# Optimization experiments

Hardware: AMD Instinct MI355X
Metric: run time of the kernel (lower is better)

## Reference

```python
"""Hybrid bidirectional encoder trunk: 2 layers over a 2-D token grid (row = t // GRID_W, col = t % GRID_W).

Each layer:  x += 0.5*SwiGLU(RMSNorm(x));  x += Mixer(RMSNorm(x));  x += 0.5*SwiGLU(RMSNorm(x))
  even layer Mixer: one combined projection -> [A: global GQA with qk-RMSNorm + 2-D axial rotary |
                     B: windowed (+-128) GQA with 1-D rotary and per-head sink logit] -> concat -> out proj
  odd  layer Mixer: 2-D neighbourhood attention (min(8,ROWS) x 16 clamped window, learned 2-D relative bias)
Final RMSNorm.
Input  x: (BATCH, SEQ, D_MODEL) float32.  Output: (BATCH, SEQ, D_MODEL).
"""
import jax, jax.numpy as jnp
from jax import lax
import numpy as np

D_MODEL = 1024
BATCH = 1
SEQ = 16384
DEPTH = 2

HEAD_DIM = 64
A_HEADS = 8
A_KV = 2
B_HEADS = 8
B_KV = 2
C_HEADS = 16
D_FF = 2816
GRID_W = 64
Q_BLOCK = 128
WINDOW = 128
NA_KH = 8
NA_KW = 16
ROPE_THETA = 10000.0
EPS = 1e-6
EVEN_IN = (A_HEADS + 2 * A_KV + B_HEADS + 2 * B_KV) * HEAD_DIM
EVEN_OUT = (A_HEADS + B_HEADS) * HEAD_DIM
ODD_IN = 3 * C_HEADS * HEAD_DIM
ODD_OUT = C_HEADS * HEAD_DIM
NEG_INF = -1e30


def rms_norm(x, g):
    xf = x.astype(jnp.float32)
    y = xf * lax.rsqrt(jnp.mean(xf * xf, axis=-1, keepdims=True) + EPS)
    return (y * g.astype(jnp.float32)).astype(x.dtype)


def swiglu(h, w_gate, w_up, w_down):
    return (jax.nn.silu(h @ w_gate) * (h @ w_up)) @ w_down


def rope_cos_sin(pos, dim):
    inv = ROPE_THETA ** (-jnp.arange(0, dim, 2, dtype=jnp.float32) / dim)
    ang = pos.astype(jnp.float32)[:, None] * inv[None, :]
    return jnp.cos(ang), jnp.sin(ang)


def apply_rope(x, cos, sin):
    half = x.shape[-1] // 2
    c = cos[None, :, None, :].astype(x.dtype)
    s = sin[None, :, None, :].astype(x.dtype)
    x1, x2 = x[..., :half], x[..., half:]
    return jnp.concatenate([x1 * c - x2 * s, x1 * s + x2 * c], axis=-1)


def apply_axial_rope(x, cos_r, sin_r, cos_c, sin_c):
    half = x.shape[-1] // 2
    return jnp.concatenate([apply_rope(x[..., :half], cos_r, sin_r),
                            apply_rope(x[..., half:], cos_c, sin_c)], axis=-1)


def global_gqa(q, k, v):
    bsz, s_len, h, d = q.shape
    kv = k.shape[2]
    g = h // kv
    nb = s_len // Q_BLOCK
    scale = HEAD_DIM ** -0.5
    qb = q.reshape(bsz, nb, Q_BLOCK, kv, g, d).transpose(1, 0, 2, 3, 4, 5)

    def block(qi):
        s = jnp.einsum('bqkgd,bskd->bkgqs', qi, k, preferred_element_type=jnp.float32) * scale
        p = jax.nn.softmax(s, axis=-1).astype(v.dtype)
        return jnp.einsum('bkgqs,bskd->bqkgd', p, v)

    o = lax.map(block, qb)
    return o.transpose(1, 0, 2, 3, 4, 5).reshape(bsz, s_len, h * d)


def windowed_gqa_sink(q, k, v, sink):
    bsz, s_len, h, d = q.shape
    kv = k.shape[2]
    g = h // kv
    nb = s_len // Q_BLOCK
    scale = HEAD_DIM ** -0.5
    qb = q.reshape(bsz, nb, Q_BLOCK, kv, g, d)
    pad = ((0, 0), (Q_BLOCK, Q_BLOCK), (0, 0), (0, 0))
    kb = jnp.pad(k, pad).reshape(bsz, nb + 2, Q_BLOCK, kv, d)
    vb = jnp.pad(v, pad).reshape(bsz, nb + 2, Q_BLOCK, kv, d)
    k_slab = jnp.concatenate([kb[:, :-2], kb[:, 1:-1], kb[:, 2:]], axis=2)
    v_slab = jnp.concatenate([vb[:, :-2], vb[:, 1:-1], vb[:, 2:]], axis=2)
    s = jnp.einsum('bnqkgd,bnskd->bnkgqs', qb, k_slab, preferred_element_type=jnp.float32) * scale
    blk = jnp.arange(nb)[:, None, None] * Q_BLOCK
    qpos = blk + jnp.arange(Q_BLOCK)[None, :, None]
    kpos = blk - Q_BLOCK + jnp.arange(3 * Q_BLOCK)[None, None, :]
    valid = (jnp.abs(qpos - kpos) <= WINDOW) & (kpos >= 0) & (kpos < s_len)
    s = jnp.where(valid[None, :, None, None], s, NEG_INF)
    sk = sink.astype(jnp.float32).reshape(kv, g)[None, None, :, :, None]
    m = jnp.maximum(jnp.max(s, axis=-1), sk)
    p = jnp.exp(s - m[..., None])
    denom = jnp.sum(p, axis=-1) + jnp.exp(sk - m)
    p = (p / denom[..., None]).astype(v.dtype)
    o = jnp.einsum('bnkgqs,bnskd->bnqkgd', p, v_slab)
    return o.reshape(bsz, s_len, h * d)


def neighbourhood_attention(q, k, v, rel_bias, rows):
    bsz, s_len, h, d = q.shape
    kh = min(NA_KH, rows)
    kw = NA_KW
    scale = HEAD_DIM ** -0.5
    qg = q.reshape(bsz, rows, GRID_W, h, d)
    kg = k.reshape(bsz, rows, GRID_W, h, d)
    vg = v.reshape(bsz, rows, GRID_W, h, d)
    cols = jnp.arange(GRID_W)
    col_start = jnp.clip(cols - kw // 2, 0, GRID_W - kw)
    col_idx = col_start[:, None] + jnp.arange(kw)[None, :]
    col_bias_idx = col_idx - cols[:, None] + (NA_KW - 1)

    def row_fn(args):
        q_r, r = args
        rs = jnp.clip(r - kh // 2, 0, rows - kh)
        k_rows = lax.dynamic_slice_in_dim(kg, rs, kh, axis=1)
        v_rows = lax.dynamic_slice_in_dim(vg, rs, kh, axis=1)
        k_win = k_rows[:, :, col_idx]
        v_win = v_rows[:, :, col_idx]
        row_bias_idx = rs + jnp.arange(kh) - r + (NA_KH - 1)
        bias = rel_bias[:, row_bias_idx[:, None, None], col_bias_idx[None, :, :]]
        s = jnp.einsum('bchd,bacwhd->bhcaw', q_r, k_win, preferred_element_type=jnp.float32) * scale
        s = s + bias.transpose(0, 2, 1, 3)[None].astype(jnp.float32)
        p = jax.nn.softmax(s.reshape(bsz, h, GRID_W, kh * kw), axis=-1)
        p = p.reshape(s.shape).astype(v.dtype)
        return jnp.einsum('bhcaw,bacwhd->bchd', p, v_win)

    o = lax.map(row_fn, (qg.transpose(1, 0, 2, 3, 4), jnp.arange(rows)))
    return o.transpose(1, 0, 2, 3, 4).reshape(bsz, s_len, h * d)


def even_mixer(h, w_in, q_gain, k_gain, sink, w_out, rope1, rope_axial):
    bsz, s_len, _ = h.shape
    proj = h @ w_in
    sizes = [A_HEADS * HEAD_DIM, A_KV * HEAD_DIM, A_KV * HEAD_DIM,
             B_HEADS * HEAD_DIM, B_KV * HEAD_DIM, B_KV * HEAD_DIM]
    cuts = list(np.cumsum(sizes)[:-1])
    qa, ka, va, qb, kb, vb = jnp.split(proj, cuts, axis=-1)
    hd = lambda t: t.reshape(bsz, s_len, -1, HEAD_DIM)
    qa, ka, va, qb, kb, vb = map(hd, (qa, ka, va, qb, kb, vb))
    qa = apply_axial_rope(rms_norm(qa, q_gain), *rope_axial)
    ka = apply_axial_rope(rms_norm(ka, k_gain), *rope_axial)
    oa = global_gqa(qa, ka, va)
    qb = apply_rope(qb, *rope1)
    kb = apply_rope(kb, *rope1)
    ob = windowed_gqa_sink(qb, kb, vb, sink)
    return jnp.concatenate([oa, ob], axis=-1) @ w_out


def odd_mixer(h, w_qkv, rel_bias, w_out, rows):
    bsz, s_len, _ = h.shape
    q, k, v = jnp.split(h @ w_qkv, 3, axis=-1)
    q = q.reshape(bsz, s_len, C_HEADS, HEAD_DIM)
    k = k.reshape(bsz, s_len, C_HEADS, HEAD_DIM)
    v = v.reshape(bsz, s_len, C_HEADS, HEAD_DIM)
    return neighbourhood_attention(q, k, v, rel_bias, rows) @ w_out


def setup_inputs(seed: int = 0) -> dict:
    key = jax.random.key(seed)
    ks = iter(jax.random.split(key, 32))
    f32 = jnp.float32
    n_even = (DEPTH + 1) // 2
    n_odd = DEPTH // 2

    def w(shape, fan_in):
        return jax.random.normal(next(ks), shape, f32) * (fan_in ** -0.5)

    def gain(shape):
        return 1.0 + 0.1 * jax.random.normal(next(ks), shape, f32)

    return {
        "x": jax.random.normal(next(ks), (BATCH, SEQ, D_MODEL), f32),
        "ffn1_norm": gain((DEPTH, D_MODEL)),
        "ffn1_w_gate": w((DEPTH, D_MODEL, D_FF), D_MODEL),
        "ffn1_w_up": w((DEPTH, D_MODEL, D_FF), D_MODEL),
        "ffn1_w_down": w((DEPTH, D_FF, D_MODEL), D_FF),
        "mix_norm": gain((DEPTH, D_MODEL)),
        "ffn2_norm": gain((DEPTH, D_MODEL)),
        "ffn2_w_gate": w((DEPTH, D_MODEL, D_FF), D_MODEL),
        "ffn2_w_up": w((DEPTH, D_MODEL, D_FF), D_MODEL),
        "ffn2_w_down": w((DEPTH, D_FF, D_MODEL), D_FF),
        "even_w_in": w((n_even, D_MODEL, EVEN_IN), D_MODEL),
        "a_q_norm": gain((n_even, HEAD_DIM)),
        "a_k_norm": gain((n_even, HEAD_DIM)),
        "b_sink": 0.5 * jax.random.normal(next(ks), (n_even, B_HEADS), f32),
        "even_w_out": w((n_even, EVEN_OUT, D_MODEL), EVEN_OUT),
        "odd_w_qkv": w((n_odd, D_MODEL, ODD_IN), D_MODEL),
        "c_rel_bias": 0.1 * jax.random.normal(next(ks), (n_odd, C_HEADS, 2 * NA_KH - 1, 2 * NA_KW - 1), f32),
        "odd_w_out": w((n_odd, ODD_OUT, D_MODEL), ODD_OUT),
        "final_norm": gain((D_MODEL,)),
    }


def reference(x, ffn1_norm, ffn1_w_gate, ffn1_w_up, ffn1_w_down, mix_norm,
              ffn2_norm, ffn2_w_gate, ffn2_w_up, ffn2_w_down,
              even_w_in, a_q_norm, a_k_norm, b_sink, even_w_out,
              odd_w_qkv, c_rel_bias, odd_w_out, final_norm):
    s_len = x.shape[1]
    rows = s_len // GRID_W
    pos = jnp.arange(s_len)
    rope1 = rope_cos_sin(pos, HEAD_DIM)
    cos_r, sin_r = rope_cos_sin(pos // GRID_W, HEAD_DIM // 2)
    cos_c, sin_c = rope_cos_sin(pos % GRID_W, HEAD_DIM // 2)
    rope_axial = (cos_r, sin_r, cos_c, sin_c)
    for layer in range(DEPTH):
        i = layer // 2
        h = rms_norm(x, ffn1_norm[layer])
        x = x + 0.5 * swiglu(h, ffn1_w_gate[layer], ffn1_w_up[layer], ffn1_w_down[layer])
        h = rms_norm(x, mix_norm[layer])
        if layer % 2 == 0:
            x = x + even_mixer(h, even_w_in[i], a_q_norm[i], a_k_norm[i], b_sink[i],
                               even_w_out[i], rope1, rope_axial)
        else:
            x = x + odd_mixer(h, odd_w_qkv[i], c_rel_bias[i], odd_w_out[i], rows)
        h = rms_norm(x, ffn2_norm[layer])
        x = x + 0.5 * swiglu(h, ffn2_w_gate[layer], ffn2_w_up[layer], ffn2_w_down[layer])
    return rms_norm(x, final_norm)
```

## Files before the change

kernel.hip:

```cpp
#include <hip/hip_runtime.h>
#include <hip/hip_cooperative_groups.h>
#include <hip/hip_bf16.h>
#include <cstdio>
#include <cstdint>
#include <cmath>
namespace cg = cooperative_groups;

constexpr int SEQ = 16384, DMODEL = 1024, DFF = 2816, NGU = 2 * DFF;
constexpr float RMS_EPS = 1e-6f;
constexpr float LOG2E = 1.4426950408889634f;
constexpr float QSCALE = 0.125f * 1.4426950408889634f;

namespace pg8 {
#define PG8_LAS __attribute__((address_space(3)))
typedef unsigned short bf16_t;
typedef short bf16x8 __attribute__((ext_vector_type(8)));
typedef float f32x4 __attribute__((ext_vector_type(4)));
typedef unsigned u32x4 __attribute__((ext_vector_type(4)));
#define WT_RSRC(base) __builtin_amdgcn_make_buffer_rsrc((void*)(base), 0, 0x7fffffff, 0x00020000)
#define WT_STORE16(rsrc, byteoff, v) __builtin_amdgcn_raw_buffer_store_b128((v), (rsrc), (int)(byteoff), 0, 16)
constexpr int BM = 256, BK = 64, HALF = 128, HTB = HALF * BK * 2  , STAGE_BYTES = 8 * HTB, NXCD = 8, WGM = 8;

__host__ __device__ __forceinline__ int lds_byte(int r, int c) { const int st = (r >> 4) * 2 + (c >> 5), rr = r & 15, cc = c & 31, ob = rr * 64 + cc * 2; return st * 1024 + (ob ^ (((ob >> 9) & 1) << 5)); }
__host__ __device__ __forceinline__ void stage_rc(int b, int& R, int& C) { const int st = b / 1024, sb = b % 1024, swz = sb ^ (((sb >> 9) & 1) << 5); R = (st >> 1) * 16 + swz / 64; C = (st & 1) * 32 + (swz % 64) / 2; }
// ... 49 lines not shown
};
template <bool F32IN> struct EpiRes {
    static constexpr bool PERM = true, AFTER_DRAIN = false, HAS_PRE = false, IS_FINAL = false;
    const float* in_f32; bf16_t* xb; u64* sqa; float alpha;
    __device__ __forceinline__ void finish(const f32x4& v0, const f32x4& v1, unsigned off, float& ss) const {
        u32x4 w; w.x = cvt_pk_bf16(v0[0], v0[1]); w.y = cvt_pk_bf16(v0[2], v0[3]); w.z = cvt_pk_bf16(v1[0], v1[1]); w.w = cvt_pk_bf16(v1[2], v1[3]);
        WT_STORE16(WT_RSRC(xb), off * 2u, w);
        ss += ((v0[0] * v0[0] + v0[1] * v0[1]) + (v0[2] * v0[2] + v0[3] * v0[3])) + ((v1[0] * v1[0] + v1[1] * v1[1]) + (v1[2] * v1[2] + v1[3] * v1[3]));
    }
    __device__ __forceinline__ void operator()(const f32x4 (&acc)[2][2][4][2], const Unit& u, int wr, int wc, int fr, int fq) const {
        const unsigned row0 = u.pm * BM + wr * 64 + fr, col0 = u.pn * BM + wc * 32 + 8 * fq;
        if constexpr (F32IN) {
#pragma unroll
            for (int ai = 0; ai < 2; ++ai)
#pragma unroll
                for (int mp = 0; mp < 2; ++mp) {
                    f32x4 o[2][2][2];
#pragma unroll
                    for (int mm = 0; mm < 2; ++mm)
#pragma unroll
                        for (int bj = 0; bj < 2; ++bj) { const unsigned off = (row0 + ai * HALF + (2 * mp + mm) * 16) * 1024u + col0 + bj * HALF;
                            o[mm][bj][0] = *(const f32x4*)(in_f32 + off); o[mm][bj][1] = *(const f32x4*)(in_f32 + (off + 4u)); }
#pragma unroll
                    for (int mm = 0; mm < 2; ++mm) { const int m = 2 * mp + mm; const unsigned row = row0 + ai * HALF + m * 16; float ss = 0.f;
#pragma unroll
                        for (int bj = 0; bj < 2; ++bj) finish(o[mm][bj][0] + acc[ai][bj][m][0] * alpha, o[mm][bj][1] + acc[ai][bj][m][1] * alpha, row * 1024u + col0 + bj * HALF, ss);
                        ss += __shfl_xor(ss, 16); ss += __shfl_xor(ss, 32);
                        if (fq == 0) atomicAdd(sqa + row, (u64)(ss * 1048576.f)); }
                    __builtin_amdgcn_sched_barrier(0);
                }
        } else {
            u32x4 t[2][4][2];
#pragma unroll
            for (int ai = 0; ai < 2; ++ai)
#pragma unroll
                for (int m = 0; m < 4; ++m)
#pragma unroll
                    for (int bj = 0; bj < 2; ++bj) t[ai][m][bj] = *(const u32x4*)(xb + ((row0 + ai * HALF + m * 16) * 1024u + col0 + bj * HALF));
            __builtin_amdgcn_sched_barrier(0);
#pragma unroll
            for (int ai = 0; ai < 2; ++ai) {
#pragma unroll
                for (int m = 0; m < 4; ++m) { const unsigned row = row0 + ai * HALF + m * 16; float ss = 0.f;
#pragma unroll
                    for (int bj = 0; bj < 2; ++bj) { const u32x4 w0 = t[ai][m][bj];
                        const f32x4 o0 = {__builtin_bit_cast(float, w0.x << 16), __builtin_bit_cast(float, w0.x & 0xffff0000u), __builtin_bit_cast(float, w0.y << 16), __builtin_bit_cast(float, w0.y & 0xffff0000u)};
                        const f32x4 o1 = {__builtin_bit_cast(float, w0.z << 16), __builtin_bit_cast(float, w0.z & 0xffff0000u), __builtin_bit_cast(float, w0.w << 16), __builtin_bit_cast(float, w0.w & 0xffff0000u)};
                        finish(o0 + acc[ai][bj][m][0] * alpha, o1 + acc[ai][bj][m][1] * alpha, row * 1024u + col0 + bj * HALF, ss); }
                    ss += __shfl_xor(ss, 16); ss += __shfl_xor(ss, 32);
                    if (fq == 0) atomicAdd(sqa + row, (u64)(ss * 1048576.f)); }
                __builtin_amdgcn_sched_barrier(0);
            }
        }
    }
};
struct EpiFinal {
    static constexpr bool PERM = true, AFTER_DRAIN = false, HAS_PRE = false, IS_FINAL = true;
    const bf16_t* xb; float* out; u64* sqa; unsigned* cnt; const float* gain; float alpha;
    __device__ __forceinline__ void fin(f32x4 (&acc)[2][2][4][2], const Unit& u, int tid, int wr, int wc, int fr, int fq) const {
        const unsigned row0 = u.pm * BM + wr * 64 + fr, col0 = u.pn * BM + wc * 32 + 8 * fq;
        {
            u32x4 t[2][4][2];
#pragma unroll
            for (int ai = 0; ai < 2; ++ai)
#pragma unroll
                for (int m = 0; m < 4; ++m)
#pragma unroll
                    for (int bj = 0; bj < 2; ++bj) t[ai][m][bj] = *(const u32x4*)(xb + ((row0 + ai * HALF + m * 16) * 1024u + col0 + bj * HALF));
            __builtin_amdgcn_sched_barrier(0);
#pragma unroll
            for (int ai = 0; ai < 2; ++ai)
#pragma unroll
                for (int m = 0; m < 4; ++m) { const unsigned row = row0 + ai * HALF + m * 16; float ss = 0.f;
#pragma unroll
                    for (int bj = 0; bj < 2; ++bj) { const u32x4 w0 = t[ai][m][bj];
                        const f32x4 o0 = {__builtin_bit_cast(float, w0.x << 16), __builtin_bit_cast(float, w0.x & 0xffff0000u), __builtin_bit_cast(float, w0.y << 16), __builtin_bit_cast(float, w0.y & 0xffff0000u)};
                        const f32x4 o1 = {__builtin_bit_cast(float, w0.z << 16), __builtin_bit_cast(float, w0.z & 0xffff0000u), __builtin_bit_cast(float, w0.w << 16), __builtin_bit_cast(float, w0.w & 0xffff0000u)};
                        const f32x4 v0 = o0 + acc[ai][bj][m][0] * alpha, v1 = o1 + acc[ai][bj][m][1] * alpha;
                        acc[ai][bj][m][0] = v0; acc[ai][bj][m][1] = v1;
                        ss += ((v0[0] * v0[0] + v0[1] * v0[1]) + (v0[2] * v0[2] + v0[3] * v0[3])) + ((v1[0] * v1[0] + v1[1] * v1[1]) + (v1[2] * v1[2] + v1[3] * v1[3])); }
                    ss += __shfl_xor(ss, 16); ss += __shfl_xor(ss, 32);
                    if (fq == 0) atomicAdd(sqa + row, (u64)(ss * 1048576.f)); }
        }
        asm volatile("s_waitcnt vmcnt(0)" ::: "memory");
        __builtin_amdgcn_s_barrier();
        unsigned* cw = cnt + 64 * u.pm;
        if (tid == 0) (void)__hip_atomic_fetch_add(cw, 1u, __ATOMIC_RELAXED, __HIP_MEMORY_SCOPE_AGENT);
        if (tid < 64) {
            unsigned sp = 0;
            while ((unsigned)__builtin_amdgcn_readfirstlane(__hip_atomic_load(cw, __ATOMIC_RELAXED, __HIP_MEMORY_SCOPE_AGENT)) < 4u) { __builtin_amdgcn_s_sleep(1); if (++sp > (1u << 20)) break; }
            __builtin_amdgcn_fence(__ATOMIC_ACQUIRE, "agent");
            asm volatile("s_waitcnt vmcnt(0)" ::: "memory");
        }
        asm volatile("" ::: "memory"); __builtin_amdgcn_s_barrier(); asm volatile("" ::: "memory");
        f32x4 gv[2][2];
#pragma unroll
        for (int bj = 0; bj < 2; ++bj) { gv[bj][0] = *(const f32x4*)(gain + col0 + bj * HALF); gv[bj][1] = *(const f32x4*)(gain + col0 + bj * HALF + 4); }
#pragma unroll
        for (int ai = 0; ai < 2; ++ai)
#pragma unroll
            for (int m = 0; m < 4; ++m) { const unsigned row = row0 + ai * HALF + m * 16;
                const u64 tot = __hip_atomic_load(sqa + row, __ATOMIC_RELAXED, __HIP_MEMORY_SCOPE_AGENT);
                const float sc = __builtin_amdgcn_rsqf((float)tot * (1.f / (1048576.f * 1024.f)) + 1e-6f);
#pragma unroll
                for (int bj = 0; bj < 2; ++bj) { const unsigned off = row * 1024u + col0 + bj * HALF;
                    *(f32x4*)(out + off) = acc[ai][bj][m][0] * sc * gv[bj][0]; *(f32x4*)(out + (off + 4u)) = acc[ai][bj][m][1] * sc * gv[bj][1]; } }
// ... 414 lines not shown
#endif
#ifndef REP_ATT_E
#define REP_ATT_E 1
#endif
#ifndef REP_ATT_O
#define REP_ATT_O 1
#endif
#ifndef REP_GU
#define REP_GU 1
#endif
#ifndef REP_PROJ
#define REP_PROJ 1
#endif
constexpr int LDS_BYTES = 135168;
static_assert(attn_body::ATTN_LDS_TOTAL <= 131072, "attention LDS inside the ring");

constexpr size_t SZ_WGU = (size_t)NGU * DMODEL * 2, SZ_WD = (size_t)DMODEL * DFF * 2;
constexpr size_t WS_WGU = 0;
constexpr size_t WS_WD = WS_WGU + 4 * SZ_WGU;
constexpr size_t WS_WIN = WS_WD + 4 * SZ_WD;
constexpr size_t WS_WOE = WS_WIN + (size_t)1536 * 1024 * 2;
constexpr size_t WS_WQKV = WS_WOE + (size_t)1024 * 1024 * 2;
constexpr size_t WS_WOO = WS_WQKV + (size_t)3072 * 1024 * 2;
constexpr size_t WS_XB = WS_WOO + (size_t)1024 * 1024 * 2;
constexpr size_t WS_PART = WS_XB + (size_t)SEQ * DMODEL * 2;
constexpr size_t WS_U = WS_PART + (size_t)SEQ * 16 * 4;
constexpr size_t WS_PROJ = WS_U, WS_O = WS_U + (size_t)SEQ * 3072 * 2, WS_END = WS_O + (size_t)SEQ * 1024 * 2;
static_assert(WS_END <= 268435456 && WS_U % 256 == 0, "d_ws map");

struct Args { const float* in[19]; float* out; unsigned char* ws; };
typedef unsigned long long u64;
__device__ __forceinline__ u64 ldptr(LAS u64* PT, int i) { const u64 v = PT[i]; const unsigned lo = __builtin_amdgcn_readfirstlane((unsigned)v), hi = __builtin_amdgcn_readfirstlane((unsigned)(v >> 32)); return ((u64)hi << 32) | lo; }

__device__ __forceinline__ unsigned f2bf(float f) { unsigned u = __builtin_bit_cast(unsigned, f); return (u + 0x7fffu + ((u >> 16) & 1u)) >> 16; }
__device__ __forceinline__ unsigned pk2(float lo, float hi) { return f2bf(lo) | (f2bf(hi) << 16); }
__device__ __forceinline__ float bf2f(unsigned short b) { return __builtin_bit_cast(float, (unsigned)b << 16); }
#define LDS_WAIT() asm volatile("s_waitcnt lgkmcnt(0)" ::: "memory")
__device__ __forceinline__ float wave_sum(float v) {
#pragma unroll
    for (int o = 1; o < 64; o <<= 1) v += __shfl_xor(v, o);
    return v;
}
__device__ __forceinline__ void transpose_item(const float* W, int K, int N, bf16* WT, const float* gain, int mode, LAS float* scr, int item, int lane) {
    const int nblk = N / 32, kb = item / nblk, nb = item % nblk, k0 = 64 * kb, n0 = 32 * nb;
    {
        const int kk8 = lane >> 3, seg = lane & 7;
        f32x4 w[8]; float gk[8];
#pragma unroll
        for (int i = 0; i < 8; ++i) { w[i] = __builtin_nontemporal_load((const GAS f32x4*)(W + (size_t)(k0 + 8 * i + kk8) * N + n0 + 4 * seg)); gk[i] = gain ? gain[k0 + 8 * i + kk8] : 1.f; }
#pragma unroll
        for (int i = 0; i < 8; ++i) { LAS float* d = scr + (8 * i + kk8) * 33 + 4 * seg; const f32x4 v = w[i] * gk[i]; d[0] = v.x; d[1] = v.y; d[2] = v.z; d[3] = v.w; }
    }
    LDS_WAIT(); asm volatile("" ::: "memory");
    const int d0 = (mode == 0) ? n0 : ((n0 >> 7) * 256 + (n0 & 127) + (mode == 2 ? 128 : 0));
    const auto wrs = __builtin_amdgcn_make_buffer_rsrc((void*)WT, 0, 0x7fffffff, 0x00020000);
    const int c = lane & 7;
#pragma unroll
    for (int j = 0; j < 4; ++j) { const int n = (lane >> 3) + 8 * j; const LAS float* s = scr + (8 * c) * 33 + n;
        v4u o; o.x = pk2(s[0 * 33], s[1 * 33]); o.y = pk2(s[2 * 33], s[3 * 33]); o.z = pk2(s[4 * 33], s[5 * 33]); o.w = pk2(s[6 * 33], s[7 * 33]);
        __builtin_amdgcn_raw_buffer_store_b128(o, wrs, (int)((((unsigned)(d0 + n)) * (unsigned)K + k0 + 8 * c) * 2u), 0, 16); }
    LDS_WAIT(); asm volatile("" ::: "memory");
}

__device__ __forceinline__ void cs_of(float ang, float& c, float& s) {
    double t = (double)ang * 0.15915494309189535; t -= __builtin_rint(t); const float r = (float)t;
    c = __builtin_amdgcn_cosf(r); s = __builtin_amdgcn_sinf(r);
}

#define P_IN(i) ((const float*)(const GAS float*)ldptr(PT, (i)))
#define P_WSB(off) ((bf16*)(GAS bf16*)(ldptr(PT, 20) + (off)))
__device__ __forceinline__ void conv_weights(LAS u64* PT, LAS unsigned char* ldsl, const unsigned mask, const int worker, const int nworkers, const int wave, const int lane) {
    LAS float* scr = (LAS float*)(ldsl + wave * 16384);
    bf16* WGU = P_WSB(WS_WGU); bf16* WD = P_WSB(WS_WD);
    constexpr int I_G = 16 * 88, I_D = 44 * 32, I_IN = 16 * 48, I_O = 16 * 32, I_QKV = 16 * 96;
    for (int it = worker; ; it += nworkers) {
        int r = it;
#define CONV_ENTRY(bit, cnt, call) if (mask & (1u << (bit))) { if (r < (cnt)) { call; continue; } r -= (cnt); }
#define FFN_ITEMS(f_, L_, GI, WG, WU, WDN) { const size_t wo = (size_t)(L_) * DMODEL * DFF; \
            CONV_ENTRY(3 * (f_) + 0, I_G, transpose_item(P_IN(WG) + wo, DMODEL, DFF, WGU + (size_t)(f_) * NGU * DMODEL, P_IN(GI) + (L_) * DMODEL, 1, scr, r, lane)) \
            CONV_ENTRY(3 * (f_) + 1, I_G, transpose_item(P_IN(WU) + wo, DMODEL, DFF, WGU + (size_t)(f_) * NGU * DMODEL, P_IN(GI) + (L_) * DMODEL, 2, scr, r, lane)) \
            CONV_ENTRY(3 * (f_) + 2, I_D, transpose_item(P_IN(WDN) + wo, DFF, DMODEL, WD + (size_t)(f_) * DMODEL * DFF, nullptr, 0, scr, r, lane)) }
        FFN_ITEMS(0, 0, 1, 2, 3, 4)
        FFN_ITEMS(1, 0, 6, 7, 8, 9)
        FFN_ITEMS(2, 1, 1, 2, 3, 4)
        FFN_ITEMS(3, 1, 6, 7, 8, 9)
#undef FFN_ITEMS
        CONV_ENTRY(12, I_IN, transpose_item(P_IN(10), DMODEL, 1536, P_WSB(WS_WIN), P_IN(5), 0, scr, r, lane))
        CONV_ENTRY(13, I_O, transpose_item(P_IN(14), DMODEL, DMODEL, P_WSB(WS_WOE), nullptr, 0, scr, r, lane))
        CONV_ENTRY(14, I_QKV, transpose_item(P_IN(15), DMODEL, 3072, P_WSB(WS_WQKV), P_IN(5) + DMODEL, 0, scr, r, lane))
        CONV_ENTRY(15, I_O, transpose_item(P_IN(17), DMODEL, DMODEL, P_WSB(WS_WOO), nullptr, 0, scr, r, lane))
#undef CONV_ENTRY
        break;
    }
}
#undef P_IN
#undef P_WSB
__device__ __forceinline__ void conv_in_tail(LAS u64* PT, LAS unsigned char* ldsl, const unsigned mask, const int nwg, const int G, const int bx, const int wave, const int lane) {
    const int rem = nwg % G, first = rem;
    if (bx >= first) conv_weights(PT, ldsl, mask, (bx - first) * NWAVES + wave, (G - first) * NWAVES, wave, lane);
}
#define RLX_AGENT __ATOMIC_RELAXED, __HIP_MEMORY_SCOPE_AGENT
#define XB_TMO      128
#define XB_XCNT(j)  (256  + 64 * (j))
#define XB_XSUB(j)  (1280 + 64 * (j))
#define XB_XGEN(j)  (2304 + 64 * (j))
#define XB_TOP      3328
#define XB_TOPGEN   3392
#define XCD_BAR_WORDS 3456
#define XB_SPIN_CAP (1u << 18)

__device__ __forceinline__ unsigned xb_ld(unsigned* p)              { return __hip_atomic_load(p, __ATOMIC_RELAXED, __HIP_MEMORY_SCOPE_AGENT); }
__device__ __forceinline__ unsigned xb_add(unsigned* p, unsigned v) { return __hip_atomic_fetch_add(p, v, __ATOMIC_RELAXED, __HIP_MEMORY_SCOPE_AGENT); }
__device__ __forceinline__ unsigned xb_xcc_id() { return (unsigned)__builtin_amdgcn_s_getreg((3 << 11) | 20) & 0xFu; }
#define XB_SPIN(cond, bar) do { unsigned _sp = 0; while (cond) { __builtin_amdgcn_s_sleep(1); \
    if ((++_sp & 255u) == 0u) { if (xb_ld(&(bar)[XB_TMO])) break; if (_sp > XB_SPIN_CAP) { atomicAdd(&(bar)[XB_TMO], 1u); break; } } } } while (0)

struct XcdBarrier {
    unsigned* bar; unsigned x;
    volatile LAS unsigned* st;
};

__device__ __forceinline__ XcdBarrier xcd_barrier_post(unsigned* bar, volatile LAS unsigned* st) {
    XcdBarrier b; b.bar = bar; b.x = xb_xcc_id(); b.st = st;
    if (threadIdx.x == 0) (void)xb_add(&bar[XB_XCNT(b.x)], 1u);
    return b;
}
__device__ __forceinline__ void xcd_barrier_complete(unsigned* bar, unsigned x, unsigned& nloc, unsigned& nx) {
    const unsigned G = gridDim.x * gridDim.y * gridDim.z;
    unsigned sum, cnt, mine, sp = 0u;
    for (;;) {
        sum = 0u; cnt = 0u; mine = 0u;
#pragma unroll
        for (unsigned j = 0; j < 16; ++j) { const unsigned c = xb_ld(&bar[XB_XCNT(j)]); sum += c; cnt += (c > 0u) ? 1u : 0u; mine = (j == x) ? c : mine; }
        if (sum == G) break;
        __builtin_amdgcn_s_sleep(1);
        if ((++sp & 255u) == 0u) { if (xb_ld(&bar[XB_TMO])) break; if (sp > XB_SPIN_CAP) { atomicAdd(&bar[XB_TMO], 1u); break; } }
    }
    nloc = mine > 0u ? mine : 1u; nx = cnt > 0u ? cnt : 1u;
}

__device__ __forceinline__ void xcd_barrier(const XcdBarrier& b) {
    asm volatile("s_waitcnt vmcnt(0)" ::: "memory");
    __syncthreads();
    if (threadIdx.x == 0) {
        unsigned* bar = b.bar;
        __builtin_amdgcn_s_waitcnt(0);
        unsigned nloc = b.st[0], nx = b.st[1];
        if (nloc == 0u) { xcd_barrier_complete(bar, b.x, nloc, nx); b.st[0] = nloc; b.st[1] = nx; }
        const unsigned old = xb_add(&bar[XB_XSUB(b.x)], 1u);
        const unsigned gen = old / nloc;
        if (old + 1u == (gen + 1u) * nloc) {
            __builtin_amdgcn_fence(__ATOMIC_RELEASE, "agent");
            asm volatile("s_waitcnt vmcnt(0)" ::: "memory");
            const unsigned og = xb_add(&bar[XB_TOP], 1u);
            const unsigned tg = og / nx;
            if (og + 1u == (tg + 1u) * nx) xb_add(&bar[XB_TOPGEN], 1u);
            else XB_SPIN(xb_ld(&bar[XB_TOPGEN]) == tg, bar);
            __builtin_amdgcn_fence(__ATOMIC_ACQUIRE, "agent");
            xb_add(&bar[XB_XGEN(b.x)], 1u);
            asm volatile("s_waitcnt vmcnt(0)" ::: "memory");
        } else {
            XB_SPIN(xb_ld(&bar[XB_XGEN(b.x)]) == gen, bar);
            __builtin_amdgcn_fence(__ATOMIC_ACQUIRE, "agent");
            asm volatile("s_waitcnt vmcnt(0)" ::: "memory");
        }
    }
    __syncthreads();
}

constexpr size_t WS_BAR = WS_PART + 512 * 1024;
__global__ void __launch_bounds__(NWAVES * 64, 2) fwd_megakernel(Args args) {
    extern __shared__ __attribute__((aligned(16))) unsigned char lds[];
    cg::grid_group grid = cg::this_grid();
    LAS unsigned char* ldsl = (LAS unsigned char*)lds;
#define FRESH() int tid = threadIdx.x; asm volatile("" : "+v"(tid)); int G = gridDim.x, bx = blockIdx.x; asm volatile("" : "+s"(G), "+s"(bx)); \
    const int lane = tid & 63, wave = __builtin_amdgcn_readfirstlane(tid >> 6); const int gw = bx * NWAVES + wave, NGW = G * NWAVES; (void)lane; (void)gw; (void)NGW;
    LAS u64* PT = (LAS u64*)(ldsl + 131072);
    if (threadIdx.x == 0) {
#pragma unroll
        for (int i = 0; i < 19; ++i) PT[i] = (u64)args.in[i];
        PT[19] = (u64)args.out; PT[20] = (u64)args.ws;
        ((volatile LAS unsigned*)(ldsl + 131072 + 256))[0] = 0u; ((volatile LAS unsigned*)(ldsl + 131072 + 256))[1] = 0u;
    }
    __syncthreads();
    int par = 0;
#define P_IN(i) ((const float*)(const GAS float*)ldptr(PT, (i)))
#define P_OUT ((float*)(GAS float*)ldptr(PT, 19))
#define P_WSB(off) ((bf16*)(GAS bf16*)(ldptr(PT, 20) + (off)))
#define P_SUMQ ((u64*)(GAS u64*)(ldptr(PT, 20) + WS_PART))

#ifndef NO_P0
    {
        FRESH();
        bf16* XB = P_WSB(WS_XB); u64* SUMQ = P_SUMQ;
        for (int rep = 0; rep < REP_P0; ++rep) {
        conv_weights(PT, ldsl, 0x0003u, gw, NGW, wave, lane);
        if (bx == 0) { unsigned* bw = (unsigned*)(GAS unsigned*)(ldptr(PT, 20) + WS_BAR); for (int i = tid; i < XCD_BAR_WORDS + 64 * 64; i += NWAVES * 64) bw[i] = 0u; }
        const float* x = P_IN(0); const auto xrs = __builtin_amdgcn_make_buffer_rsrc((void*)XB, 0, 0x7fffffff, 0x00020000);
        for (int m0 = gw; m0 < SEQ; m0 += 2 * NGW) {
            f32x4 v[2][4]; float s[2];
#pragma unroll
            for (int q = 0; q < 2; ++q) { const int m = m0 + q * NGW; const GAS f32x4* xr = (const GAS f32x4*)(x + (size_t)(m < SEQ ? m : m0) * DMODEL) + lane;
#pragma unroll
                for (int j = 0; j < 4; ++j) v[q][j] = xr[64 * j]; }
#pragma unroll
            for (int q = 0; q < 2; ++q) { const int m = m0 + q * NGW; s[q] = 0.f;
#pragma unroll
                for (int j = 0; j < 4; ++j) s[q] += (v[q][j].x * v[q][j].x + v[q][j].y * v[q][j].y) + (v[q][j].z * v[q][j].z + v[q][j].w * v[q][j].w);
                s[q] = wave_sum(s[q]);
                if (m < SEQ) {
#pragma unroll
                    for (int j = 0; j < 4; ++j) { typedef unsigned v2u __attribute__((ext_vector_type(2))); const v2u w2 = {pk2(v[q][j].x, v[q][j].y), pk2(v[q][j].z, v[q][j].w)};
                        __builtin_amdgcn_raw_buffer_store_b64(w2, xrs, (int)(((unsigned)m * DMODEL + 256u * j + 4u * lane) * 2u), 0, 16); }
                    if (lane == 0) { SUMQ[m] = (unsigned long long)(s[q] * 1048576.f); SUMQ[SEQ + m] = 0ull; }
                } }
        }
        }
    }
    grid.sync();
    { XcdBarrier b0 = xcd_barrier_post((unsigned*)(GAS unsigned*)(ldptr(PT, 20) + WS_BAR), (volatile LAS unsigned*)(ldsl + 131072 + 256)); (void)b0; }
#define GRID_BAR() do { XcdBarrier b_; b_.bar = (unsigned*)(GAS unsigned*)(ldptr(PT, 20) + WS_BAR); b_.x = xb_xcc_id(); b_.st = (volatile LAS unsigned*)(ldsl + 131072 + 256); xcd_barrier(b_); } while (0)
#endif

#pragma unroll 1
    for (int L = 0; L < 2; ++L) {
#pragma unroll 1
        for (int h2 = 0; h2 < 2; ++h2) {
            const int f = 2 * L + h2;
#ifndef NO_GU
            {
                FRESH();
                u64* SUMQ = P_SUMQ; pg8::Gemm g{P_WSB(WS_XB), P_WSB(WS_WGU) + (size_t)f * NGU * DMODEL, SEQ, NGU, DMODEL}; pg8::StaticOrder S; S.init(SEQ, NGU, G, bx);
                pg8::EpiGU E{P_WSB(WS_U), SUMQ + par * SEQ, SUMQ + (par ^ 1) * SEQ};
                for (int rep = 0; rep < ((f == 0) ? REP_GU : 1); ++rep)
                pg8::gemm_phase<pg8::EpiGU, pg8::StaticOrder, true, true>(ldsl, g, S, E);
                { const unsigned cm = (f == 0) ? 0x301Cu : (f == 1) ? 0x02C0u : (f == 2) ? 0xCC00u : 0u; if (cm) conv_in_tail(PT, ldsl, cm, (SEQ / 256) * (NGU / 256), G, bx, wave, lane); }
            }
#endif
            GRID_BAR();
#ifndef NO_DOWN
            {
                FRESH();
                u64* SUMQ = P_SUMQ; pg8::Gemm g{P_WSB(WS_U), P_WSB(WS_WD) + (size_t)f * DMODEL * DFF, SEQ, DMODEL, DFF}; pg8::StaticOrder S; S.init(SEQ, DMODEL, G, bx);
                if (f == 0) { pg8::EpiRes<true> E{P_IN(0), P_WSB(WS_XB), SUMQ + (par ^ 1) * SEQ, 0.5f}; pg8::gemm_phase<pg8::EpiRes<true>, pg8::StaticOrder, true, true>(ldsl, g, S, E); }
                else if (f == 3) { pg8::EpiFinal E{P_WSB(WS_XB), P_OUT, SUMQ + (par ^ 1) * SEQ, (unsigned*)(GAS unsigned*)(ldptr(PT, 20) + WS_BAR) + XCD_BAR_WORDS, P_IN(18), 0.5f};
                    pg8::gemm_phase<pg8::EpiFinal, pg8::StaticOrder, true, true>(ldsl, g, S, E); }
                else { pg8::EpiRes<false> E{nullptr, P_WSB(WS_XB), SUMQ + (par ^ 1) * SEQ, 0.5f}; pg8::gemm_phase<pg8::EpiRes<false>, pg8::StaticOrder, true, true>(ldsl, g, S, E); }
                par ^= 1;
            }
#endif
            if (f == 3) break;
            GRID_BAR();
            if (h2 == 1) continue;
            const int NPROJ = (L == 0) ? 1536 : 3072;
#ifndef NO_PROJ
            {
                FRESH();
                u64* SUMQ = P_SUMQ; pg8::Gemm g{P_WSB(WS_XB), (L == 0) ? P_WSB(WS_WIN) : P_WSB(WS_WQKV), SEQ, NPROJ, DMODEL}; pg8::StaticOrder S; S.init(SEQ, NPROJ, G, bx);
                pg8::EpiProj E{P_WSB(WS_PROJ), (unsigned)NPROJ, SUMQ + par * SEQ, SUMQ + (par ^ 1) * SEQ, (L == 0) ? 0 : 1024, QSCALE};
                for (int rep = 0; rep < REP_PROJ; ++rep)
                pg8::gemm_phase<pg8::EpiProj, pg8::StaticOrder, true, true>(ldsl, g, S, E);
                if (L == 0) conv_in_tail(PT, ldsl, 0x0120u, (SEQ / 256) * (1536 / 256), G, bx, wave, lane);
            }
#endif
            GRID_BAR();
            if (L == 0) {
#ifndef NO_POST
                {
                FRESH();
                const int seg = lane & 7, ts = lane >> 3;
                const float* pq = P_IN(11); const float* pk = P_IN(12); bf16* PROJ = P_WSB(WS_PROJ);
                float i32[8], i64[8], gq[8], gk[8];
#pragma unroll
                for (int j = 0; j < 8; ++j) {
                    i32[j] = (float)::exp2(-(double)(8 * (seg & 1) + j) * (2.0 / 32.0) * 13.287712379549449);
                    i64[j] = (float)::exp2(-(double)(8 * (seg & 3) + j) * (2.0 / 64.0) * 13.287712379549449);
                    gq[j] = pq[8 * seg + j]; gk[j] = pk[8 * seg + j]; }
                const auto prs = __builtin_amdgcn_make_buffer_rsrc((void*)PROJ, 0, 0x7fffffff, 0x00020000);
                for (int grp = gw; grp < SEQ / 8; grp += NGW) {
                    const int tok = grp * 8 + ts;
                    GAS v4u* row = (GAS v4u*)(PROJ + (size_t)tok * 1536) + seg;
                    v4u ra[10], rb[10];
#pragma unroll
                    for (int i = 0; i < 10; ++i) { ra[i] = row[8 * i]; rb[i] = row[96 + 8 * i]; }
                    float ca[8], sa[8], cb[8], sb[8];
                    const float pa = (float)((seg < 4) ? (tok >> 6) : (tok & 63)), pb = (float)tok;
#pragma unroll
                    for (int j = 0; j < 8; ++j) { cs_of(pa * i32[j], ca[j], sa[j]); cs_of(pb * i64[j], cb[j], sb[j]); }
#pragma unroll
                    for (int i = 0; i < 10; ++i) {
                        {
                            float v[8]; const v4u w = ra[i];
                            v[0] = __builtin_bit_cast(float, w.x << 16); v[1] = __builtin_bit_cast(float, w.x & 0xffff0000u); v[2] = __builtin_bit_cast(float, w.y << 16); v[3] = __builtin_bit_cast(float, w.y & 0xffff0000u);
                            v[4] = __builtin_bit_cast(float, w.z << 16); v[5] = __builtin_bit_cast(float, w.z & 0xffff0000u); v[6] = __builtin_bit_cast(float, w.w << 16); v[7] = __builtin_bit_cast(float, w.w & 0xffff0000u);
                            float ss = ((v[0] * v[0] + v[1] * v[1]) + (v[2] * v[2] + v[3] * v[3])) + ((v[4] * v[4] + v[5] * v[5]) + (v[6] * v[6] + v[7] * v[7]));
                            ss += __shfl_xor(ss, 1); ss += __shfl_xor(ss, 2); ss += __shfl_xor(ss, 4);
                            const float rs = __builtin_amdgcn_rsqf(ss * (1.f / 64.f) + RMS_EPS) * ((i < 8) ? QSCALE : 1.f);
                            float o[8];
#pragma unroll
                            for (int j = 0; j < 8; ++j) { const float nv = v[j] * rs * ((i < 8) ? gq[j] : gk[j]); const float pr = __shfl_xor(nv, 2);
                                o[j] = (seg & 2) ? (pr * sa[j] + nv * ca[j]) : (nv * ca[j] - pr * sa[j]); }
                            v4u r; r.x = pk2(o[0], o[1]); r.y = pk2(o[2], o[3]); r.z = pk2(o[4], o[5]); r.w = pk2(o[6], o[7]);
                            __builtin_amdgcn_raw_buffer_store_b128(r, prs, (int)(((unsigned)tok * 1536u + 64u * i + 8u * seg) * 2u), 0, 16);
                        }
                        {
                            float v[8]; const v4u w = rb[i];
                            v[0] = __builtin_bit_cast(float, w.x << 16); v[1] = __builtin_bit_cast(float, w.x & 0xffff0000u); v[2] = __builtin_bit_cast(float, w.y << 16); v[3] = __builtin_bit_cast(float, w.y & 0xffff0000u);
                            v[4] = __builtin_bit_cast(float, w.z << 16); v[5] = __builtin_bit_cast(float, w.z & 0xffff0000u); v[6] = __builtin_bit_cast(float, w.w << 16); v[7] = __builtin_bit_cast(float, w.w & 0xffff0000u);
                            const float qs = (i < 8) ? QSCALE : 1.f;
                            float o[8];
#pragma unroll
                            for (int j = 0; j < 8; ++j) { const float nv = v[j] * qs; const float pr = __shfl_xor(nv, 4);
                                o[j] = (seg & 4) ? (pr * sb[j] + nv * cb[j]) : (nv * cb[j] - pr * sb[j]); }
                            v4u r; r.x = pk2(o[0], o[1]); r.y = pk2(o[2], o[3]); r.z = pk2(o[4], o[5]); r.w = pk2(o[6], o[7]);
                            __builtin_amdgcn_raw_buffer_store_b128(r, prs, (int)(((unsigned)tok * 1536u + 768u + 64u * i + 8u * seg) * 2u), 0, 16);
                        }
                    }
                }
                }
                GRID_BAR();
#endif
                FRESH();
                {
                const attn_body::bf16* P = (const attn_body::bf16*)P_WSB(WS_PROJ); attn_body::bf16* O = (attn_body::bf16*)P_WSB(WS_O);
#define EVEN_KV(u_, kc_, vc_, t0_) { const int uu_ = (u_) & 511, h_ = uu_ & 7, qb_ = uu_ >> 3, kvh_ = h_ >> 2; \
                    if ((u_) < 512) { kc_ = 512 + kvh_ * 64; vc_ = 640 + kvh_ * 64; t0_ = 0; } else { kc_ = 1280 + kvh_ * 64; vc_ = 1408 + kvh_ * 64; t0_ = min(max(qb_ * 4 - 2, 0), 248); } }
                bool pre = false;
                for (int u = bx; u < 1024; u += G) {
                    const int uu = u & 511, h = uu & 7, qb = uu >> 3;
                    int kc, vc, t0; EVEN_KV(u, kc, vc, t0)
                    const int un = u + G; int nkc = 0, nvc = 0, nt0 = 0; const bool hn = un < 1024; if (hn) EVEN_KV(un, nkc, nvc, nt0)
                    const attn_body::bf16* nK = hn ? P + nkc : nullptr; const attn_body::bf16* nV = hn ? P + nvc : nullptr;
                    if (u < 512) attn_body::attn_unit<0, 8>(P + h * 64, P + kc, P + vc, O + h * 64, 1536, qb * 256, 0, 256, 0.f, nullptr, false, pre, false, nK, nV, nt0, (char*)lds);
                    else attn_body::attn_unit<1, 8>(P + 768 + h * 64, P + kc, P + vc, O + 512 + h * 64, 1536, qb * 256, t0, 8, P_IN(13)[h] * LOG2E, nullptr, false, pre, false, nK, nV, nt0, (char*)lds);
                    pre = hn;
                }
#ifdef PROBE_B2
                for (int u = bx + 512; u < 1024; u += G) {
                    const int uu = u & 511, h = uu & 7, qb = uu >> 3; int kc, vc, t0; EVEN_KV(u, kc, vc, t0)
                    attn_body::attn_unit<1, 8>(P + 768 + h * 64, P + kc, P + vc, O + 512 + h * 64, 1536, qb * 256, t0, 8, P_IN(13)[h] * LOG2E, nullptr, false, false, false, nullptr, nullptr, 0, (char*)lds);
                }
#endif
#undef EVEN_KV
                }
            } else {
                FRESH();
                int hb = -1;
#ifdef PROBE_NA24
                for (int u = bx; u < 1024; u += G) {
                    const int h = u & 15, qb = u >> 4; const int t0 = min(max(qb * 4 - 4, 0), 232);
                    const attn_body::bf16* P = (const attn_body::bf16*)P_WSB(WS_PROJ); attn_body::bf16* O = (attn_body::bf16*)P_WSB(WS_O);
                    attn_body::attn_unit<2, 8>(P + h * 64, P + 1024 + h * 64, P + 2048 + h * 64, O + h * 64, 3072, qb * 256, t0, 24, 0.f, P_IN(16) + h * 465, h != hb, false, false, nullptr, nullptr, 0, (char*)lds); hb = h;
                }
#endif
                {
                const attn_body::bf16* P = (const attn_body::bf16*)P_WSB(WS_PROJ); attn_body::bf16* O = (attn_body::bf16*)P_WSB(WS_O);
                bool pre = false;
                for (int u = bx; u < 1024; u += G) {
                    const int h = u & 15, qb = u >> 4; const int t0 = min(max(qb * 4 - 4, 0), 244);
                    const int un = u + G; const bool hn = un < 1024; const int nh = un & 15, nqb = un >> 4, nt0 = min(max(nqb * 4 - 4, 0), 244);
                    attn_body::attn_unit<2, 8>(P + h * 64, P + 1024 + h * 64, P + 2048 + h * 64, O + h * 64, 3072, qb * 256, t0, 12, 0.f, P_IN(16) + h * 465, h != hb, pre, pre,
                                               hn ? P + 1024 + nh * 64 : nullptr, hn ? P + 2048 + nh * 64 : nullptr, nt0, (char*)lds); hb = h;
                    pre = hn;
                }
                }
            }
            GRID_BAR();
#ifndef NO_OUT
            {
                FRESH();
                u64* SUMQ = P_SUMQ; float* OUT = P_OUT; pg8::Gemm g{P_WSB(WS_O), (L == 0) ? P_WSB(WS_WOE) : P_WSB(WS_WOO), SEQ, DMODEL, DMODEL}; pg8::StaticOrder S; S.init(SEQ, DMODEL, G, bx);
                pg8::EpiRes<false> E{nullptr, P_WSB(WS_XB), SUMQ + (par ^ 1) * SEQ, 1.0f}; par ^= 1;
                pg8::gemm_phase<pg8::EpiRes<false>, pg8::StaticOrder, true, true>(ldsl, g, S, E);
            }
// ... 27 lines not shown
```

Baseline: 1.939 ms.

## Fuse qk-RMSNorm and rotary into even-layer projection GEMM epilogue

Moves the even layer's qk-RMSNorm, 2-D axial rotary and 1-D rotary from a separate post-projection pass into a new GEMM epilogue. The in-projection weights are permuted during conversion so each wave's accumulator tile covers a head's matching rotary halves. This removes a full re-read and re-write of the projection buffer and one grid barrier. In exchange the epilogue does more math (cos/sin per element, cross-lane swaps), which may lengthen the GEMM tail, and the weight permutation must match the epilogue layout exactly.

Result: no change. 1.948 ms (median of 2 runs) (+0.4%).

```diff
diff --git a/kernel.hip b/kernel.hip
--- a/kernel.hip
+++ b/kernel.hip
@@ -125,6 +125,96 @@
                 __builtin_amdgcn_sched_barrier(0);
             }
         }
+    }
+};
+__device__ __forceinline__ void cs_f64(float ang, float& c, float& s) {
+    double t = (double)ang * 0.15915494309189535; t -= __builtin_rint(t); const float r = (float)t;
+    c = __builtin_amdgcn_cosf(r); s = __builtin_amdgcn_sinf(r);
+}
+struct EpiProjEven {
+    static constexpr bool PERM = true, AFTER_DRAIN = false, HAS_PRE = true, IS_FINAL = false;
+    bf16_t* O; const u64* sq; u64* sqz; const float* gq; const float* gk; const float* rope; float qscale;
+    __device__ __forceinline__ void pre_first(const Unit& u, PG8_LAS unsigned char* lds, int tid) const {
+        if (tid < 256) ((PG8_LAS float*)(lds + SCALE_LDS))[tid] = row_scale(sq, u.pm * BM + tid);
+    }
+    __device__ __forceinline__ void operator()(const f32x4 (&acc)[2][2][4][2], const Unit& u, const Unit& nx, bool has_next, int par, PG8_LAS unsigned char* lds, int tid, int wr, int wc, int fr, int fq) const {
+        u64 nsq = 0; const bool ld = has_next && tid < 256; if (ld) nsq = sq[nx.pm * BM + tid];
+        const PG8_LAS float* sc = (const PG8_LAS float*)(lds + SCALE_LDS) + par * 256;
+        const unsigned rl0 = wr * 64 + fr, row0 = u.pm * BM + rl0; const auto rs_ = WT_RSRC(O);
+        const int hs = u.pn * 4 + wc;
+        const unsigned ocol = 64u * hs + 8u * fq;
+        const bool zr = (u.pn == 0) && (wc == 0) && (fq == 0);
+        const bool isq = (hs < 8) || (hs >= 12 && hs < 20);
+        const float qs = isq ? qscale : 1.f;
+        const bool hi32 = (fq & 2) != 0;
+        if (hs < 10) {
+            const float* gp = (hs < 8) ? gq : gk;
+            f32x4 g[2][2], iv[2];
+#pragma unroll
+            for (int bj = 0; bj < 2; ++bj)
+#pragma unroll
+                for (int n = 0; n < 2; ++n) g[bj][n] = *(const f32x4*)(gp + 32 * bj + 8 * fq + 4 * n);
+#pragma unroll
+            for (int n = 0; n < 2; ++n) iv[n] = *(const f32x4*)(rope + 8 * (fq & 1) + 4 * n) * 0.15915494309189535f;
+#pragma unroll
+            for (int ai = 0; ai < 2; ++ai) {
+#pragma unroll
+                for (int m = 0; m < 4; ++m) { const unsigned row = row0 + ai * HALF + m * 16; const float s = sc[rl0 + ai * HALF + m * 16]; if (zr) sqz[row] = 0ull;
+                    f32x4 v[2][2]; float ss = 0.f;
+#pragma unroll
+                    for (int bj = 0; bj < 2; ++bj)
+#pragma unroll
+                        for (int n = 0; n < 2; ++n) { v[bj][n] = acc[ai][bj][m][n] * s; ss += (v[bj][n][0] * v[bj][n][0] + v[bj][n][1] * v[bj][n][1]) + (v[bj][n][2] * v[bj][n][2] + v[bj][n][3] * v[bj][n][3]); }
+                    ss += __shfl_xor(ss, 16); ss += __shfl_xor(ss, 32);
+                    const float rs = __builtin_amdgcn_rsqf(ss * (1.f / 64.f) + 1e-6f) * qs;
+#pragma unroll
+                    for (int bj = 0; bj < 2; ++bj) { const float pos = (float)(bj ? (row & 63u) : (row >> 6)); float o[8];
+#pragma unroll
+                        for (int n = 0; n < 2; ++n)
+#pragma unroll
+                            for (int j = 0; j < 4; ++j) { const float nv = v[bj][n][j] * rs * g[bj][n][j];
+                                const auto rr = __builtin_amdgcn_permlane32_swap(__builtin_bit_cast(unsigned, nv), __builtin_bit_cast(unsigned, nv), false, false);
+                                const float pr = __builtin_bit_cast(float, hi32 ? rr[0] : rr[1]);
+                                const float rev = pos * iv[n][j]; const float c = __builtin_amdgcn_cosf(rev), sn = __builtin_amdgcn_sinf(rev);
+                                o[4 * n + j] = hi32 ? (pr * sn + nv * c) : (nv * c - pr * sn); }
+                        u32x4 w; w.x = cvt_pk_bf16(o[0], o[1]); w.y = cvt_pk_bf16(o[2], o[3]); w.z = cvt_pk_bf16(o[4], o[5]); w.w = cvt_pk_bf16(o[6], o[7]);
+                        WT_STORE16(rs_, (row * 1536u + ocol + 32u * bj) * 2u, w); } }
+                __builtin_amdgcn_sched_barrier(0);
+            }
+        } else if (hs >= 12 && hs < 22) {
+            f32x4 iv[2];
+#pragma unroll
+            for (int n = 0; n < 2; ++n) iv[n] = *(const f32x4*)(rope + 16 + 8 * fq + 4 * n);
+#pragma unroll
+            for (int ai = 0; ai < 2; ++ai) {
+#pragma unroll
+                for (int m = 0; m < 4; ++m) { const unsigned row = row0 + ai * HALF + m * 16; const float s = sc[rl0 + ai * HALF + m * 16] * qs; if (zr) sqz[row] = 0ull;
+                    float o1[8], o2[8]; const float pos = (float)row;
+#pragma unroll
+                    for (int n = 0; n < 2; ++n)
+#pragma unroll
+                        for (int j = 0; j < 4; ++j) { float c, sn; cs_f64(pos * iv[n][j], c, sn);
+                            const float x1 = acc[ai][0][m][n][j] * s, x2 = acc[ai][1][m][n][j] * s;
+                            o1[4 * n + j] = x1 * c - x2 * sn; o2[4 * n + j] = x1 * sn + x2 * c; }
+                    u32x4 w; w.x = cvt_pk_bf16(o1[0], o1[1]); w.y = cvt_pk_bf16(o1[2], o1[3]); w.z = cvt_pk_bf16(o1[4], o1[5]); w.w = cvt_pk_bf16(o1[6], o1[7]);
+                    WT_STORE16(rs_, (row * 1536u + ocol) * 2u, w);
+                    w.x = cvt_pk_bf16(o2[0], o2[1]); w.y = cvt_pk_bf16(o2[2], o2[3]); w.z = cvt_pk_bf16(o2[4], o2[5]); w.w = cvt_pk_bf16(o2[6], o2[7]);
+                    WT_STORE16(rs_, (row * 1536u + ocol + 32u) * 2u, w); }
+                __builtin_amdgcn_sched_barrier(0);
+            }
+        } else {
+#pragma unroll
+            for (int ai = 0; ai < 2; ++ai) {
+#pragma unroll
+                for (int m = 0; m < 4; ++m) { const unsigned row = row0 + ai * HALF + m * 16; const float s = sc[rl0 + ai * HALF + m * 16]; if (zr) sqz[row] = 0ull;
+#pragma unroll
+                    for (int bj = 0; bj < 2; ++bj) { const f32x4 v0 = acc[ai][bj][m][0] * s, v1 = acc[ai][bj][m][1] * s;
+                        u32x4 w; w.x = cvt_pk_bf16(v0[0], v0[1]); w.y = cvt_pk_bf16(v0[2], v0[3]); w.z = cvt_pk_bf16(v1[0], v1[1]); w.w = cvt_pk_bf16(v1[2], v1[3]);
+                        WT_STORE16(rs_, (row * 1536u + ocol + 32u * bj) * 2u, w); } }
+                __builtin_amdgcn_sched_barrier(0);
+            }
+        }
+        if (ld) ((PG8_LAS float*)(lds + SCALE_LDS))[(par ^ 1) * 256 + tid] = __builtin_amdgcn_rsqf((float)nsq * (1.f / (1048576.f * 1024.f)) + 1e-6f);
     }
 };
 struct EpiFinal {
@@ -645,7 +735,7 @@
         for (int i = 0; i < 8; ++i) { LAS float* d = scr + (8 * i + kk8) * 33 + 4 * seg; const f32x4 v = w[i] * gk[i]; d[0] = v.x; d[1] = v.y; d[2] = v.z; d[3] = v.w; }
     }
     LDS_WAIT(); asm volatile("" ::: "memory");
-    const int d0 = (mode == 0) ? n0 : ((n0 >> 7) * 256 + (n0 & 127) + (mode == 2 ? 128 : 0));
+    const int d0 = (mode == 0) ? n0 : (mode == 3) ? ((n0 & ~255) + 128 * ((n0 >> 5) & 1) + 32 * ((n0 & 255) >> 6)) : ((n0 >> 7) * 256 + (n0 & 127) + (mode == 2 ? 128 : 0));
     const auto wrs = __builtin_amdgcn_make_buffer_rsrc((void*)WT, 0, 0x7fffffff, 0x00020000);
     const int c = lane & 7;
 #pragma unroll
@@ -678,7 +768,7 @@
         FFN_ITEMS(2, 1, 1, 2, 3, 4)
         FFN_ITEMS(3, 1, 6, 7, 8, 9)
 #undef FFN_ITEMS
-        CONV_ENTRY(12, I_IN, transpose_item(P_IN(10), DMODEL, 1536, P_WSB(WS_WIN), P_IN(5), 0, scr, r, lane))
+        CONV_ENTRY(12, I_IN, transpose_item(P_IN(10), DMODEL, 1536, P_WSB(WS_WIN), P_IN(5), 3, scr, r, lane))
         CONV_ENTRY(13, I_O, transpose_item(P_IN(14), DMODEL, DMODEL, P_WSB(WS_WOE), nullptr, 0, scr, r, lane))
         CONV_ENTRY(14, I_QKV, transpose_item(P_IN(15), DMODEL, 3072, P_WSB(WS_WQKV), P_IN(5) + DMODEL, 0, scr, r, lane))
         CONV_ENTRY(15, I_O, transpose_item(P_IN(17), DMODEL, DMODEL, P_WSB(WS_WOO), nullptr, 0, scr, r, lane))
@@ -761,6 +851,7 @@
     __syncthreads();
 }
 
+constexpr size_t WS_ROPE = WS_PART + 768 * 1024;
 constexpr size_t WS_BAR = WS_PART + 512 * 1024;
 __global__ void __launch_bounds__(NWAVES * 64, 2) fwd_megakernel(Args args) {
     extern __shared__ __attribute__((aligned(16))) unsigned char lds[];
@@ -789,6 +880,8 @@
         for (int rep = 0; rep < REP_P0; ++rep) {
         conv_weights(PT, ldsl, 0x0003u, gw, NGW, wave, lane);
         if (bx == 0) { unsigned* bw = (unsigned*)(GAS unsigned*)(ldptr(PT, 20) + WS_BAR); for (int i = tid; i < XCD_BAR_WORDS + 64 * 64; i += NWAVES * 64) bw[i] = 0u; }
+        if (bx == 0 && tid < 48) { float* rt = (float*)(GAS float*)(ldptr(PT, 20) + WS_ROPE);
+            rt[tid] = (tid < 16) ? (float)::exp2(-(double)tid * (2.0 / 32.0) * 13.287712379549449) : (float)::exp2(-(double)(tid - 16) * (2.0 / 64.0) * 13.287712379549449); }
         const float* x = P_IN(0); const auto xrs = __builtin_amdgcn_make_buffer_rsrc((void*)XB, 0, 0x7fffffff, 0x00020000);
         for (int m0 = gw; m0 < SEQ; m0 += 2 * NGW) {
             f32x4 v[2][4]; float s[2];
@@ -850,69 +943,18 @@
             {
                 FRESH();
                 u64* SUMQ = P_SUMQ; pg8::Gemm g{P_WSB(WS_XB), (L == 0) ? P_WSB(WS_WIN) : P_WSB(WS_WQKV), SEQ, NPROJ, DMODEL}; pg8::StaticOrder S; S.init(SEQ, NPROJ, G, bx);
-                pg8::EpiProj E{P_WSB(WS_PROJ), (unsigned)NPROJ, SUMQ + par * SEQ, SUMQ + (par ^ 1) * SEQ, (L == 0) ? 0 : 1024, QSCALE};
-                for (int rep = 0; rep < REP_PROJ; ++rep)
-                pg8::gemm_phase<pg8::EpiProj, pg8::StaticOrder, true, true>(ldsl, g, S, E);
-                if (L == 0) conv_in_tail(PT, ldsl, 0x0120u, (SEQ / 256) * (1536 / 256), G, bx, wave, lane);
+                if (L == 0) {
+                    pg8::EpiProjEven E{P_WSB(WS_PROJ), SUMQ + par * SEQ, SUMQ + (par ^ 1) * SEQ, P_IN(11), P_IN(12), (const float*)(const GAS float*)(ldptr(PT, 20) + WS_ROPE), QSCALE};
+                    pg8::gemm_phase<pg8::EpiProjEven, pg8::StaticOrder, true, true>(ldsl, g, S, E);
+                    conv_in_tail(PT, ldsl, 0x0120u, (SEQ / 256) * (1536 / 256), G, bx, wave, lane);
+                } else {
+                    pg8::EpiProj E{P_WSB(WS_PROJ), (unsigned)NPROJ, SUMQ + par * SEQ, SUMQ + (par ^ 1) * SEQ, 1024, QSCALE};
+                    pg8::gemm_phase<pg8::EpiProj, pg8::StaticOrder, true, true>(ldsl, g, S, E);
+                }
             }
 #endif
             GRID_BAR();
             if (L == 0) {
-#ifndef NO_POST
-                {
-                FRESH();
-                const int seg = lane & 7, ts = lane >> 3;
-                const float* pq = P_IN(11); const float* pk = P_IN(12); bf16* PROJ = P_WSB(WS_PROJ);
-                float i32[8], i64[8], gq[8], gk[8];
-#pragma unroll
-                for (int j = 0; j < 8; ++j) {
-                    i32[j] = (float)::exp2(-(double)(8 * (seg & 1) + j) * (2.0 / 32.0) * 13.287712379549449);
-                    i64[j] = (float)::exp2(-(double)(8 * (seg & 3) + j) * (2.0 / 64.0) * 13.287712379549449);
-                    gq[j] = pq[8 * seg + j]; gk[j] = pk[8 * seg + j]; }
-                const auto prs = __builtin_amdgcn_make_buffer_rsrc((void*)PROJ, 0, 0x7fffffff, 0x00020000);
-                for (int grp = gw; grp < SEQ / 8; grp += NGW) {
-                    const int tok = grp * 8 + ts;
-                    GAS v4u* row = (GAS v4u*)(PROJ + (size_t)tok * 1536) + seg;
-                    v4u ra[10], rb[10];
-#pragma unroll
-                    for (int i = 0; i < 10; ++i) { ra[i] = row[8 * i]; rb[i] = row[96 + 8 * i]; }
-                    float ca[8], sa[8], cb[8], sb[8];
-                    const float pa = (float)((seg < 4) ? (tok >> 6) : (tok & 63)), pb = (float)tok;
-#pragma unroll
-                    for (int j = 0; j < 8; ++j) { cs_of(pa * i32[j], ca[j], sa[j]); cs_of(pb * i64[j], cb[j], sb[j]); }
-#pragma unroll
-                    for (int i = 0; i < 10; ++i) {
-                        {
-                            float v[8]; const v4u w = ra[i];
-                            v[0] = __builtin_bit_cast(float, w.x << 16); v[1] = __builtin_bit_cast(float, w.x & 0xffff0000u); v[2] = __builtin_bit_cast(float, w.y << 16); v[3] = __builtin_bit_cast(float, w.y & 0xffff0000u);
-                            v[4] = __builtin_bit_cast(float, w.z << 16); v[5] = __builtin_bit_cast(float, w.z & 0xffff0000u); v[6] = __builtin_bit_cast(float, w.w << 16); v[7] = __builtin_bit_cast(float, w.w & 0xffff0000u);
-                            float ss = ((v[0] * v[0] + v[1] * v[1]) + (v[2] * v[2] + v[3] * v[3])) + ((v[4] * v[4] + v[5] * v[5]) + (v[6] * v[6] + v[7] * v[7]));
-                            ss += __shfl_xor(ss, 1); ss += __shfl_xor(ss, 2); ss += __shfl_xor(ss, 4);
-                            const float rs = __builtin_amdgcn_rsqf(ss * (1.f / 64.f) + RMS_EPS) * ((i < 8) ? QSCALE : 1.f);
-                            float o[8];
-#pragma unroll
-                            for (int j = 0; j < 8; ++j) { const float nv = v[j] * rs * ((i < 8) ? gq[j] : gk[j]); const float pr = __shfl_xor(nv, 2);
-                                o[j] = (seg & 2) ? (pr * sa[j] + nv * ca[j]) : (nv * ca[j] - pr * sa[j]); }
-                            v4u r; r.x = pk2(o[0], o[1]); r.y = pk2(o[2], o[3]); r.z = pk2(o[4], o[5]); r.w = pk2(o[6], o[7]);
-                            __builtin_amdgcn_raw_buffer_store_b128(r, prs, (int)(((unsigned)tok * 1536u + 64u * i + 8u * seg) * 2u), 0, 16);
-                        }
-                        {
-                            float v[8]; const v4u w = rb[i];
-                            v[0] = __builtin_bit_cast(float, w.x << 16); v[1] = __builtin_bit_cast(float, w.x & 0xffff0000u); v[2] = __builtin_bit_cast(float, w.y << 16); v[3] = __builtin_bit_cast(float, w.y & 0xffff0000u);
-                            v[4] = __builtin_bit_cast(float, w.z << 16); v[5] = __builtin_bit_cast(float, w.z & 0xffff0000u); v[6] = __builtin_bit_cast(float, w.w << 16); v[7] = __builtin_bit_cast(float, w.w & 0xffff0000u);
-                            const float qs = (i < 8) ? QSCALE : 1.f;
-                            float o[8];
-#pragma unroll
-                            for (int j = 0; j < 8; ++j) { const float nv = v[j] * qs; const float pr = __shfl_xor(nv, 4);
-                                o[j] = (seg & 4) ? (pr * sb[j] + nv * cb[j]) : (nv * cb[j] - pr * sb[j]); }
-                            v4u r; r.x = pk2(o[0], o[1]); r.y = pk2(o[2], o[3]); r.z = pk2(o[4], o[5]); r.w = pk2(o[6], o[7]);
-                            __builtin_amdgcn_raw_buffer_store_b128(r, prs, (int)(((unsigned)tok * 1536u + 768u + 64u * i + 8u * seg) * 2u), 0, 16);
-                        }
-                    }
-                }
-                }
-                GRID_BAR();
-#endif
                 FRESH();
                 {
                 const attn_body::bf16* P = (const attn_body::bf16*)P_WSB(WS_PROJ); attn_body::bf16* O = (attn_body::bf16*)P_WSB(WS_O);
```
